# Optimization experiments

Measured on AMD Instinct MI355X. Metric: run time of the kernel, lower is better.

The kernel has to match this reference:

```python
"""One inference step (DEPTH layers) of a hybrid causal decoder with parallel gated branches.

Layer (pre-RMSNorm, plain residual adds):
  h  = x + 1/2 * SwiGLU_1(RMSNorm(x))                       # macaron half-step FFN (before mixing)
  u  = RMSNorm(h)                                           # shared normalised input of all mixers
  [B | C | V | Z | Gc | Gp] = u @ w_in                      # single combined input projection
  conv branch  : y_c = (B * conv3(C * V)) @ w_conv_out      # depthwise causal width-3 conv
  pool branch  : per group g (windows 2,4,8,16): trailing mean over k_g positions minus token,
                 per-group linear map 256->512, concat -> D_MODEL, per-channel scale
  merge        : m = sigmoid(Gc) * y_c + sigmoid(Gp) * y_p ; h = h + m @ w_o
  h  = h + 1/2 * SwiGLU_2(RMSNorm(h))                       # macaron half-step FFN (after mixing)
Final RMSNorm. 16 learned meta tokens are prepended to prompt sequences and dropped from y_prompt.

Inputs:
  x_prompt   (BATCH, SEQ, D_MODEL)          prompt tokens at positions 16..SEQ+15
  x_sample   (DEC_BATCH, DEC_SEQ, D_MODEL)  sample tokens at positions PAST_LEN..PAST_LEN+DEC_SEQ-1
  state_conv (DEPTH, DEC_BATCH, CONV_W-1, D_CONV)   last 2 pre-conv rows (C*V)
  state_pool (DEPTH, DEC_BATCH, MAX_WIN-1, D_POOL)  last 15 pooling-input rows (Z)
  weights (leading DEPTH axis for per-layer weights)
Output tuple:
  (y_prompt (BATCH, SEQ, D_MODEL),
   y_sample (DEC_BATCH, DEC_SEQ, D_MODEL),
   new_conv_prompt (DEPTH, BATCH, CONV_W-1, D_CONV),
   new_pool_prompt (DEPTH, BATCH, MAX_WIN-1, D_POOL),
   new_conv_sample (DEPTH, DEC_BATCH, CONV_W-1, D_CONV),
   new_pool_sample (DEPTH, DEC_BATCH, MAX_WIN-1, D_POOL))
"""
import jax, jax.numpy as jnp
from jax import lax

D_MODEL = 2048
BATCH = 4
SEQ = 2048
DEPTH = 1
DEC_BATCH = 128
DEC_SEQ = 8
PAST_LEN = 16384

N_META = 16
D_CONV = D_MODEL
CONV_W = 3
D_POOL = D_MODEL // 2
POOL_WINDOWS = (2, 4, 8, 16)
N_POOL_GROUPS = len(POOL_WINDOWS)
POOL_GROUP = D_POOL // N_POOL_GROUPS
POOL_OUT_GROUP = D_MODEL // N_POOL_GROUPS
MAX_WIN = max(POOL_WINDOWS)
D_FF = ((8 * D_MODEL // 3 + 255) // 256) * 256
D_IN = 3 * D_CONV + D_POOL + 2 * D_MODEL
SPLITS = (D_CONV, 2 * D_CONV, 3 * D_CONV, 3 * D_CONV + D_POOL, 3 * D_CONV + D_POOL + D_MODEL)
EPS = 1e-6


def _rmsnorm(x, g):
    xf = x.astype(jnp.float32)
    r = lax.rsqrt(jnp.mean(xf * xf, axis=-1, keepdims=True) + EPS)
    return (xf * r).astype(x.dtype) * g


def _swiglu(x, wg, wu, wd):
    return (jax.nn.silu(x @ wg) * (x @ wu)) @ wd


def _short_conv(z, buf, w):
    L = z.shape[1]
    zp = jnp.concatenate([buf.astype(z.dtype), z], axis=1)
    y = w[0] * zp[:, 0:L]
    for k in range(1, CONV_W):
        y = y + w[k] * zp[:, k:k + L]
    return y, zp[:, -(CONV_W - 1):]


def _multiscale_pool(z, buf, pos):
    L = z.shape[1]
    P = MAX_WIN - 1
    zp = jnp.concatenate([buf.astype(z.dtype), z], axis=1)
    cs = jnp.cumsum(zp.astype(jnp.float32), axis=1)
    cs = jnp.concatenate([jnp.zeros_like(cs[:, :1]), cs], axis=1)
    outs = []
    for g, k in enumerate(POOL_WINDOWS):
        c0, c1 = g * POOL_GROUP, (g + 1) * POOL_GROUP
        s = cs[:, P + 1:P + 1 + L, c0:c1] - cs[:, P + 1 - k:P + 1 - k + L, c0:c1]
        cnt = jnp.minimum(k, pos + 1).astype(jnp.float32)[None, :, None]
        outs.append(s / cnt - z[:, :, c0:c1].astype(jnp.float32))
    pooled = jnp.stack(outs, axis=2).astype(z.dtype)
    return pooled, zp[:, -P:]


def _layer(x, conv_buf, pool_buf, pos, norm_ffn1, w1g, w1u, w1d, norm_mix, w_in, conv_w,
           w_conv_out, w_pool_group, pool_scale, w_o, norm_ffn2, w2g, w2u, w2d):
    b, L, _ = x.shape
    h = x + 0.5 * _swiglu(_rmsnorm(x, norm_ffn1), w1g, w1u, w1d)
    u = _rmsnorm(h, norm_mix)
    proj = u @ w_in
    b_gate, c_gate, v, z_pool, g_conv, g_pool = jnp.split(proj, SPLITS, axis=-1)
    conv_y, conv_state = _short_conv(c_gate * v, conv_buf, conv_w)
    y_conv = (b_gate * conv_y) @ w_conv_out
    pooled, pool_state = _multiscale_pool(z_pool, pool_buf, pos)
    y_pool = jnp.einsum('blgc,gcd->blgd', pooled, w_pool_group).reshape(b, L, D_MODEL) * pool_scale
    merged = jax.nn.sigmoid(g_conv) * y_conv + jax.nn.sigmoid(g_pool) * y_pool
    h = h + merged @ w_o
    h = h + 0.5 * _swiglu(_rmsnorm(h, norm_ffn2), w2g, w2u, w2d)
    return h, conv_state, pool_state


def setup_inputs(seed: int = 0) -> dict:
    key = jax.random.key(seed)
    ks = jax.random.split(key, 24)
    f32 = jnp.float32

    def nrm(k, shape, fan_in):
        return jax.random.normal(k, shape, f32) * (fan_in ** -0.5)

    def gain(k, shape):
        return 1.0 + 0.02 * jax.random.normal(k, shape, f32)

    return {
        "x_prompt": jax.random.normal(ks[0], (BATCH, SEQ, D_MODEL), f32),
        "x_sample": jax.random.normal(ks[1], (DEC_BATCH, DEC_SEQ, D_MODEL), f32),
        "state_conv": jax.random.normal(ks[2], (DEPTH, DEC_BATCH, CONV_W - 1, D_CONV), f32),
        "state_pool": jax.random.normal(ks[3], (DEPTH, DEC_BATCH, MAX_WIN - 1, D_POOL), f32),
        "meta_tokens": jax.random.normal(ks[4], (N_META, D_MODEL), f32),
        "norm_ffn1": gain(ks[5], (DEPTH, D_MODEL)),
        "w_ffn1_gate": nrm(ks[6], (DEPTH, D_MODEL, D_FF), D_MODEL),
        "w_ffn1_up": nrm(ks[7], (DEPTH, D_MODEL, D_FF), D_MODEL),
        "w_ffn1_down": nrm(ks[8], (DEPTH, D_FF, D_MODEL), D_FF),
        "norm_mix": gain(ks[9], (DEPTH, D_MODEL)),
        "w_in": nrm(ks[10], (DEPTH, D_MODEL, D_IN), D_MODEL),
        "conv_w": nrm(ks[11], (DEPTH, CONV_W, D_CONV), CONV_W),
        "w_conv_out": nrm(ks[12], (DEPTH, D_CONV, D_MODEL), D_CONV),
        "w_pool_group": nrm(ks[13], (DEPTH, N_POOL_GROUPS, POOL_GROUP, POOL_OUT_GROUP), POOL_GROUP),
        "pool_scale": gain(ks[14], (DEPTH, D_MODEL)),
        "w_o": nrm(ks[15], (DEPTH, D_MODEL, D_MODEL), D_MODEL),
        "norm_ffn2": gain(ks[16], (DEPTH, D_MODEL)),
        "w_ffn2_gate": nrm(ks[17], (DEPTH, D_MODEL, D_FF), D_MODEL),
        "w_ffn2_up": nrm(ks[18], (DEPTH, D_MODEL, D_FF), D_MODEL),
        "w_ffn2_down": nrm(ks[19], (DEPTH, D_FF, D_MODEL), D_FF),
        "norm_final": gain(ks[20], (D_MODEL,)),
    }


def reference(x_prompt, x_sample, state_conv, state_pool, meta_tokens, norm_ffn1, w_ffn1_gate,
              w_ffn1_up, w_ffn1_down, norm_mix, w_in, conv_w, w_conv_out, w_pool_group,
              pool_scale, w_o, norm_ffn2, w_ffn2_gate, w_ffn2_up, w_ffn2_down, norm_final):
    meta = jnp.broadcast_to(meta_tokens.astype(x_prompt.dtype)[None], (BATCH, N_META, D_MODEL))
    hp = jnp.concatenate([meta, x_prompt], axis=1)
    pos_p = jnp.arange(N_META + SEQ, dtype=jnp.int32)
    pos_s = PAST_LEN + jnp.arange(DEC_SEQ, dtype=jnp.int32)
    hs = x_sample
    conv_p, pool_p, conv_s, pool_s = [], [], [], []
    for l in range(DEPTH):
        lw = (norm_ffn1[l], w_ffn1_gate[l], w_ffn1_up[l], w_ffn1_down[l], norm_mix[l], w_in[l],
              conv_w[l], w_conv_out[l], w_pool_group[l], pool_scale[l], w_o[l], norm_ffn2[l],
              w_ffn2_gate[l], w_ffn2_up[l], w_ffn2_down[l])
        zbuf_c = jnp.zeros((BATCH, CONV_W - 1, D_CONV), hp.dtype)
        zbuf_p = jnp.zeros((BATCH, MAX_WIN - 1, D_POOL), hp.dtype)
        hp, cp, pp = _layer(hp, zbuf_c, zbuf_p, pos_p, *lw)
        hs, cs_, ps_ = _layer(hs, state_conv[l], state_pool[l], pos_s, *lw)
        conv_p.append(cp)
        pool_p.append(pp)
        conv_s.append(cs_)
        pool_s.append(ps_)
    y_prompt = _rmsnorm(hp[:, N_META:], norm_final)
    y_sample = _rmsnorm(hs, norm_final)
    new_conv_prompt = jnp.stack(conv_p, axis=0)
    new_pool_prompt = jnp.stack(pool_p, axis=0)
    new_conv_sample = jnp.stack(conv_s, axis=0)
    new_pool_sample = jnp.stack(pool_s, axis=0)
    return (y_prompt, y_sample, new_conv_prompt, new_pool_prompt, new_conv_sample, new_pool_sample)
```

## Files before the change

### kernel.hip

```cpp
#include <hip/hip_runtime.h>
#include <hip/hip_cooperative_groups.h>
#include <cstdio>
#include <cstdint>
namespace cg = cooperative_groups;

namespace pg8 {
#define PG8_LAS __attribute__((address_space(3)))
typedef unsigned short bf16_t;
typedef short bf16x8 __attribute__((ext_vector_type(8)));
typedef float f32x4 __attribute__((ext_vector_type(4)));
typedef unsigned u32x4 __attribute__((ext_vector_type(4)));
constexpr int BM = 256, BK = 64, HALF = 128, HTB = HALF * BK * 2  , STAGE_BYTES = 8 * HTB, NXCD = 8, WGM = 8;

__host__ __device__ __forceinline__ int lds_byte(int r, int c) { const int st = (r >> 4) * 2 + (c >> 5), rr = r & 15, cc = c & 31, ob = rr * 64 + cc * 2; return st * 1024 + (ob ^ (((ob >> 9) & 1) << 5)); }
__host__ __device__ __forceinline__ void stage_rc(int b, int& R, int& C) { const int st = b / 1024, sb = b % 1024, swz = sb ^ (((sb >> 9) & 1) << 5); R = (st >> 1) * 16 + swz / 64; C = (st & 1) * 32 + (swz % 64) / 2; }
__host__ __device__ __forceinline__ int perm32(int rho) { const int n = rho >> 4, i = rho & 15; return 8 * (i >> 2) + 4 * n + (i & 3); }

struct Unit { int pm, pn; };
struct Gemm { const bf16_t* A; const bf16_t* Bt; int M, N, K, lda, ldb, agrp; };
__device__ __forceinline__ size_t acolb(const Gemm& g, const Unit& u) { return g.agrp ? (size_t)((u.pn >> 1) * 256) * 2 : (size_t)0; }

struct StaticOrder {
    int nM, nN, nwg, G, c;
    __host__ __device__ void init(int M, int N, int G_, int c_) { nM = M / BM; nN = N / BM; nwg = nM * nN; G = G_; c = c_; }
    __host__ __device__ bool next(int i, Unit& u) const {
        const long L = (long)i * G + c; if (L >= nwg) return false;
        int wgid = (int)L; { const int q = nwg / NXCD, r = nwg % NXCD, xcd = wgid % NXCD, off = wgid / NXCD; wgid = (xcd < r ? xcd * (q + 1) : r * (q + 1) + (xcd - r) * q) + off; }
        const int nig = WGM * nN, gid = wgid / nig, fm = gid * WGM, gsz = (nM - fm) < WGM ? (nM - fm) : WGM;
        u.pm = fm + ((wgid % nig) % gsz); u.pn = (wgid % nig) / gsz; return true;
    }
    __device__ __forceinline__ void a_ready(const Unit&) const {}
    __device__ __forceinline__ void done(const Unit&) const {}
};

__device__ __forceinline__ unsigned cvt_pk_bf16(float lo, float hi) { unsigned r; asm volatile("v_cvt_pk_bf16_f32 %0, %1, %2" : "=v"(r) : "v"(lo), "v"(hi)); return r; }
__device__ __forceinline__ float bf_lo(unsigned w) { return __uint_as_float(w << 16); }
__device__ __forceinline__ float bf_hi(unsigned w) { return __uint_as_float(w & 0xffff0000u); }
__device__ __forceinline__ float sigmoidf_(float x) { return __builtin_amdgcn_rcpf(1.0f + __builtin_amdgcn_exp2f(-1.4426950408889634f * x)); }
__device__ __forceinline__ u32x4 pack8(const f32x4& a, const f32x4& b) { u32x4 w; w.x = cvt_pk_bf16(a[0], a[1]); w.y = cvt_pk_bf16(a[2], a[3]); w.z = cvt_pk_bf16(b[0], b[1]); w.w = cvt_pk_bf16(b[2], b[3]); return w; }
__device__ __forceinline__ void unpack8(const u32x4& w, f32x4& a, f32x4& b) { a = (f32x4){bf_lo(w.x), bf_hi(w.x), bf_lo(w.y), bf_hi(w.y)}; b = (f32x4){bf_lo(w.z), bf_hi(w.z), bf_lo(w.w), bf_hi(w.w)}; }

struct EpiSwiglu {
    static constexpr bool PERM = true, AFTER_DRAIN = false;
    bf16_t* O; int ldc;
    __device__ __forceinline__ void operator()(const f32x4 (&acc)[2][2][4][2], const Unit& u, int wr, int wc, int fr, int fq) const {
        const int row0 = u.pm * BM + wr * 64 + fr, col0 = u.pn * HALF + wc * 32 + 8 * fq;
#pragma unroll
        for (int ai = 0; ai < 2; ++ai)
#pragma unroll
            for (int m = 0; m < 4; ++m) {
                f32x4 v[2];
#pragma unroll
                for (int n = 0; n < 2; ++n) { const f32x4 gt = acc[ai][0][m][n], up = acc[ai][1][m][n];
#pragma unroll
                    for (int e = 0; e < 4; ++e) v[n][e] = gt[e] * sigmoidf_(gt[e]) * up[e]; }
                *(u32x4*)(O + (size_t)(row0 + ai * HALF + m * 16) * ldc + col0) = pack8(v[0], v[1]);
            }
    }
};
struct EpiResid {
    static constexpr bool PERM = false, AFTER_DRAIN = false;
    float* H; int ldc; float s;
    __device__ __forceinline__ void operator()(const f32x4 (&acc)[2][2][4][2], const Unit& u, int wr, int wc, int fr, int fq) const {
        const int row0 = u.pm * BM + wr * 64 + fr, col0 = u.pn * BM + wc * 32 + 4 * fq;
#pragma unroll
        for (int ai = 0; ai < 2; ++ai)
#pragma unroll
            for (int m = 0; m < 4; ++m) { float* rowp = H + (size_t)(row0 + ai * HALF + m * 16) * ldc + col0;
#pragma unroll
                for (int bj = 0; bj < 2; ++bj)
#pragma unroll
                    for (int n = 0; n < 2; ++n) { f32x4* p = (f32x4*)(rowp + bj * HALF + n * 16); const f32x4 h = *p; *p = h + acc[ai][bj][m][n] * s; }
                if (m & 1) asm volatile("" ::: "memory"); }
    }
};
struct EpiProj {
    static constexpr bool PERM = true, AFTER_DRAIN = false;
    bf16_t *BG, *CV, *Z, *SGC, *SGP;
    __device__ __forceinline__ void operator()(const f32x4 (&acc)[2][2][4][2], const Unit& u, int wr, int wc, int fr, int fq) const {
        const int row0 = u.pm * BM + wr * 64 + fr, pn = u.pn;
        if (pn >= 8 && pn < 24) {
            const int col0 = (pn - 8) * HALF + wc * 32 + 8 * fq;
#pragma unroll
            for (int ai = 0; ai < 2; ++ai)
#pragma unroll
                for (int m = 0; m < 4; ++m)
                    *(u32x4*)(CV + (size_t)(row0 + ai * HALF + m * 16) * 2048 + col0) = pack8(acc[ai][0][m][0] * acc[ai][1][m][0], acc[ai][0][m][1] * acc[ai][1][m][1]);
        } else {
            bf16_t* base; int ld, ct; bool sg;
            if (pn < 8) { base = BG; ld = 2048; ct = pn; sg = false; }
            else if (pn < 28) { base = Z; ld = 1024; ct = pn - 24; sg = false; }
            else if (pn < 36) { base = SGC; ld = 2048; ct = pn - 28; sg = true; }
            else { base = SGP; ld = 2048; ct = pn - 36; sg = true; }
            const int col0 = ct * BM + wc * 32 + 8 * fq;
#pragma unroll
            for (int ai = 0; ai < 2; ++ai)
// ... 14 lines not shown
    __device__ __forceinline__ void operator()(const f32x4 (&acc)[2][2][4][2], const Unit& u, int wr, int wc, int fr, int fq) const {
        const int row0 = u.pm * BM + wr * 64 + fr, col0 = u.pn * BM + wc * 32 + 8 * fq;
#pragma unroll
        for (int ai = 0; ai < 2; ++ai)
#pragma unroll
            for (int m = 0; m < 4; ++m) { bf16_t* rowp = SGP + (size_t)(row0 + ai * HALF + m * 16) * 2048 + col0;
#pragma unroll
                for (int bj = 0; bj < 2; ++bj) { u32x4* p = (u32x4*)(rowp + bj * HALF); f32x4 g0, g1; unpack8(*p, g0, g1);
                    const f32x4 s0 = *(const f32x4*)(ps + col0 + bj * HALF), s1 = *(const f32x4*)(ps + col0 + bj * HALF + 4);
                    *p = pack8(g0 * s0 * acc[ai][bj][m][0], g1 * s1 * acc[ai][bj][m][1]); }
                asm volatile("" ::: "memory"); }
    }
};
struct EpiMerge {
    static constexpr bool PERM = true, AFTER_DRAIN = false;
    bf16_t* SGC; const bf16_t* MP;
    __device__ __forceinline__ void operator()(const f32x4 (&acc)[2][2][4][2], const Unit& u, int wr, int wc, int fr, int fq) const {
        const int row0 = u.pm * BM + wr * 64 + fr, col0 = u.pn * BM + wc * 32 + 8 * fq;
#pragma unroll
        for (int ai = 0; ai < 2; ++ai)
#pragma unroll
            for (int m = 0; m < 4; ++m) { const size_t off = (size_t)(row0 + ai * HALF + m * 16) * 2048 + col0;
#pragma unroll
                for (int bj = 0; bj < 2; ++bj) { u32x4* p = (u32x4*)(SGC + off + bj * HALF); f32x4 g0, g1, q0, q1; unpack8(*p, g0, g1); unpack8(*(const u32x4*)(MP + off + bj * HALF), q0, q1);
                    *p = pack8(g0 * acc[ai][bj][m][0] + q0, g1 * acc[ai][bj][m][1] + q1); }
                if (m & 1) asm volatile("" ::: "memory"); }
    }
};

template <class Epi, class Sched, bool ALIGN_EPI = false, bool SP2 = false>
__device__ __forceinline__ void gemm_phase(PG8_LAS unsigned char* lds, const Gemm g, const Sched& S, const Epi& E) {
    int tid_ = threadIdx.x; asm volatile("" : "+v"(tid_));
    const int tid = tid_, wid = __builtin_amdgcn_readfirstlane(tid >> 6), lane = tid & 63, wr = wid >> 2, wc = wid & 3, fr = lane & 15, fq = lane >> 4;
    const int K = g.K, nt = K / BK;
    unsigned voffA[2], voffB[2];
#pragma unroll
    for (int i = 0; i < 2; ++i) { int R, C; stage_rc(tid * 16 + i * 8192, R, C); const int Rb = Epi::PERM ? ((R & ~31) + perm32(R & 31)) : R;
        voffA[i] = (unsigned)(R * g.lda + C) * 2u; voffB[i] = (unsigned)(Rb * g.ldb + C) * 2u; }
    const size_t kstep = (size_t)(BK * 2);
    const size_t hstepA = (size_t)HALF * g.lda * 2, hstepB = (size_t)HALF * g.ldb * 2;
    const size_t tstepA = 2 * hstepA, tstepB = 2 * hstepB;
    const unsigned ldsw = (unsigned)wid * 1024u;
    const int aoff = lds_byte(wr * 64 + fr, fq * 8), boff = lds_byte(wc * 32 + fr, fq * 8);
#define PG8_SA(b, h) (((b) * 2 + (h)) * HTB)
#define PG8_SB(b, h) ((4 + (b) * 2 + (h)) * HTB)
#define PG8_STAGE(bufoff, gbase, voff) do { _Pragma("unroll") for (int _i = 0; _i < 2; ++_i) \
        __builtin_amdgcn_global_load_lds((const unsigned*)((const char*)(gbase) + (voff)[_i]), (PG8_LAS unsigned*)(lds + (bufoff) + ldsw + _i * 8192), 16, 0, 0); } while (0)
#define PG8_LDA(dst, b, h) do { _Pragma("unroll") for (int m = 0; m < 4; ++m) _Pragma("unroll") for (int k = 0; k < 2; ++k) dst[m][k] = *(const PG8_LAS bf16x8*)(lds + PG8_SA(b, h) + aoff + m * 2048 + k * 1024); } while (0)
#define PG8_LDB(dst, b, h) do { _Pragma("unroll") for (int n = 0; n < 2; ++n) _Pragma("unroll") for (int k = 0; k < 2; ++k) dst[n][k] = *(const PG8_LAS bf16x8*)(lds + PG8_SB(b, h) + boff + n * 2048 + k * 1024); } while (0)
#define PG8_MMA(ai, bj, At, Bt) do { __builtin_amdgcn_s_setprio(1); _Pragma("unroll") for (int m = 0; m < 4; ++m) _Pragma("unroll") for (int n = 0; n < 2; ++n) _Pragma("unroll") for (int k = 0; k < 2; ++k) \
        acc[ai][bj][m][n] = __builtin_amdgcn_mfma_f32_16x16x32_bf16(Bt[n][k], At[m][k], acc[ai][bj][m][n], 0, 0, 0); __builtin_amdgcn_s_setprio(0); } while (0)
#define PG8_WAIT_V(n) asm volatile("s_waitcnt vmcnt(" #n ")" ::: "memory")
#define PG8_WAIT_L(n) asm volatile("s_waitcnt lgkmcnt(" #n ")" ::: "memory")
#define PG8_BAR __builtin_amdgcn_s_barrier()
#define PG8_SCHED __builtin_amdgcn_sched_barrier(0)
    Unit cur, nxt; int ui = 0;
    if (!S.next(0, cur)) return;
    f32x4 acc[2][2][4][2];
#pragma unroll
    for (int a = 0; a < 2; ++a)
#pragma unroll
        for (int b = 0; b < 2; ++b)
#pragma unroll
            for (int m = 0; m < 4; ++m)
#pragma unroll
                for (int n = 0; n < 2; ++n) acc[a][b][m][n] = (f32x4){0.f, 0.f, 0.f, 0.f};
    bf16x8 At[4][2], B0[2][2], B1[2][2];
    const char* cA = (const char*)g.A + (size_t)cur.pm * tstepA + acolb(g, cur); const char* cB = (const char*)g.Bt + (size_t)cur.pn * tstepB;
    S.a_ready(cur);
    if constexpr (SP2) {
        PG8_STAGE(PG8_SB(0, 0), cB, voffB); PG8_STAGE(PG8_SB(0, 1), cB + hstepB, voffB); PG8_STAGE(PG8_SA(0, 0), cA, voffA); PG8_STAGE(PG8_SA(0, 1), cA + hstepA, voffA);
        if (wr == 1) PG8_BAR;
        PG8_WAIT_V(2); PG8_BAR;
        PG8_STAGE(PG8_SB(1, 0), cB + kstep, voffB); PG8_STAGE(PG8_SA(1, 0), cA + kstep, voffA); PG8_STAGE(PG8_SB(1, 1), cB + hstepB + kstep, voffB);
        PG8_WAIT_V(6); PG8_BAR;
    } else {
        PG8_STAGE(PG8_SB(0, 0), cB, voffB); PG8_STAGE(PG8_SA(0, 0), cA, voffA); PG8_STAGE(PG8_SB(0, 1), cB + hstepB, voffB); PG8_STAGE(PG8_SA(0, 1), cA + hstepA, voffA);
        if (wr == 1) PG8_BAR;
        PG8_WAIT_V(4); PG8_BAR;
        PG8_STAGE(PG8_SB(1, 0), cB + kstep, voffB); PG8_STAGE(PG8_SA(1, 0), cA + kstep, voffA); PG8_STAGE(PG8_SB(1, 1), cB + hstepB + kstep, voffB);
        PG8_WAIT_V(6); PG8_BAR;
    }
    for (;;) {
        const bool has_next = S.next(ui + 1, nxt);
        const char* nA = has_next ? (const char*)g.A + (size_t)nxt.pm * tstepA + acolb(g, nxt) : cA; const char* nB = has_next ? (const char*)g.Bt + (size_t)nxt.pn * tstepB : cB;
        for (int t = 0; t < nt; t += 2) {
            const bool last = (t == nt - 2);
            const char* a1 = cA + (size_t)(t + 1) * kstep;
            const char* a2 = last ? nA : cA + (size_t)(t + 2) * kstep; const char* b2 = last ? nB : cB + (size_t)(t + 2) * kstep;
            const char* a3 = a2 + kstep; const char* b3 = b2 + kstep;
            if (last && has_next) S.a_ready(nxt);
            if constexpr (SP2) {
            PG8_LDB(B0, 0, 0); PG8_LDB(B1, 0, 1); PG8_SCHED; PG8_LDA(At, 0, 0); PG8_STAGE(PG8_SA(1, 1), a1 + hstepA, voffA);
            PG8_WAIT_V(8); PG8_WAIT_L(0); PG8_BAR; PG8_MMA(0, 0, At, B0); PG8_MMA(0, 1, At, B1); PG8_BAR; PG8_SCHED;
            PG8_LDA(At, 0, 1); PG8_STAGE(PG8_SB(0, 0), b2, voffB); PG8_STAGE(PG8_SB(0, 1), b2 + hstepB, voffB); PG8_STAGE(PG8_SA(0, 0), a2, voffA);
            PG8_WAIT_V(8); PG8_WAIT_L(0); PG8_BAR; PG8_MMA(1, 0, At, B0); PG8_MMA(1, 1, At, B1); PG8_BAR; PG8_SCHED;
            PG8_LDB(B0, 1, 0); PG8_LDB(B1, 1, 1); PG8_SCHED; PG8_LDA(At, 1, 0); PG8_STAGE(PG8_SA(0, 1), a2 + hstepA, voffA);
            PG8_WAIT_V(8); PG8_WAIT_L(0); PG8_BAR; PG8_MMA(0, 0, At, B0); PG8_MMA(0, 1, At, B1); PG8_BAR; PG8_SCHED;
            PG8_LDA(At, 1, 1); PG8_STAGE(PG8_SB(1, 0), b3, voffB); PG8_STAGE(PG8_SB(1, 1), b3 + hstepB, voffB); PG8_STAGE(PG8_SA(1, 0), a3, voffA);
            PG8_WAIT_V(8); PG8_WAIT_L(0); PG8_BAR; PG8_MMA(1, 0, At, B0); PG8_MMA(1, 1, At, B1); PG8_BAR; PG8_SCHED;
            } else {
            PG8_LDB(B0, 0, 0); PG8_SCHED; PG8_LDA(At, 0, 0); PG8_STAGE(PG8_SA(1, 1), a1 + hstepA, voffA);
            PG8_WAIT_L(8); PG8_BAR; PG8_WAIT_L(0); PG8_MMA(0, 0, At, B0); PG8_BAR; PG8_SCHED;
            PG8_LDB(B1, 0, 1); PG8_STAGE(PG8_SB(0, 0), b2, voffB);
            PG8_BAR; PG8_WAIT_L(0); PG8_MMA(0, 1, At, B1); PG8_BAR;
            PG8_LDA(At, 0, 1); PG8_STAGE(PG8_SA(0, 0), a2, voffA);
            PG8_BAR; PG8_WAIT_L(0); PG8_MMA(1, 0, At, B0); PG8_BAR; PG8_SCHED;
            PG8_STAGE(PG8_SB(0, 1), b2 + hstepB, voffB);
            PG8_WAIT_V(6); PG8_BAR; PG8_MMA(1, 1, At, B1); PG8_BAR;
            PG8_LDB(B0, 1, 0); PG8_SCHED; PG8_LDA(At, 1, 0); PG8_STAGE(PG8_SA(0, 1), a2 + hstepA, voffA);
            PG8_WAIT_L(8); PG8_BAR; PG8_WAIT_L(0); PG8_MMA(0, 0, At, B0); PG8_BAR; PG8_SCHED;
            PG8_LDB(B1, 1, 1); PG8_STAGE(PG8_SB(1, 0), b3, voffB);
            PG8_BAR; PG8_WAIT_L(0); PG8_MMA(0, 1, At, B1); PG8_BAR;
            PG8_LDA(At, 1, 1); PG8_STAGE(PG8_SA(1, 0), a3, voffA);
            PG8_BAR; PG8_WAIT_L(0); PG8_MMA(1, 0, At, B0); PG8_BAR; PG8_SCHED;
            PG8_STAGE(PG8_SB(1, 1), b3 + hstepB, voffB);
            PG8_WAIT_V(6); PG8_BAR; PG8_MMA(1, 1, At, B1); PG8_BAR;
            }
// ... 78 lines not shown
}
__device__ __forceinline__ const float* src_row(const Args& a, int r) {
    if (r < MP_ROWS) { const int b = r / LP, t = r - b * LP; return t < NMETA ? a.meta + (size_t)t * DM : a.x_prompt + ((size_t)b * SEQ + (t - NMETA)) * DM; }
    if (r < MREAL) return a.x_sample + (size_t)(r - MP_ROWS) * DM;
    return nullptr;
}
__device__ __forceinline__ void p0_transpose_item(const float* W, int N, bf16* WT, int K, int k0, int n0, int drow0, LAS float* scr, int lane) {
    const int lr = lane >> 4, lc = (lane & 15) * 4;
    f32x4 v[16];
#pragma unroll
    for (int i = 0; i < 16; ++i) v[i] = *(const f32x4*)(W + (size_t)(k0 + 4 * i + lr) * N + n0 + lc);
#pragma unroll
    for (int i = 0; i < 16; ++i) { LAS float* s = scr + (4 * i + lr) * 65 + lc; s[0] = v[i].x; s[1] = v[i].y; s[2] = v[i].z; s[3] = v[i].w; }
    LDS_WAIT(); asm volatile("" ::: "memory");
    const int c = lane & 7;
#pragma unroll
    for (int j = 0; j < 8; ++j) { const int n = (lane >> 3) + 8 * j; const LAS float* s = scr + (8 * c) * 65 + n;
        v4u o; o.x = pk2(s[0 * 65], s[1 * 65]); o.y = pk2(s[2 * 65], s[3 * 65]); o.z = pk2(s[4 * 65], s[5 * 65]); o.w = pk2(s[6 * 65], s[7 * 65]);
        *(v4u*)(WT + (size_t)(drow0 + n) * K + k0 + 8 * c) = o; }
    LDS_WAIT(); asm volatile("" ::: "memory");
}
__device__ __forceinline__ bool p0_job(int& r, const float* W, int K, int N, bf16* WT, int kind, int roff, LAS float* scr, int lane) {
    const int nb = N / 64, items = (K / 64) * nb;
    if (r >= items) { r -= items; return false; }
    const int kb = r / nb, n0 = (r % nb) * 64;
    int d;
    if (kind == 0) d = roff + n0;
    else if (kind == 1) d = (n0 >> 7) * 256 + (n0 & 127);
    else if (kind == 2) d = (n0 >> 7) * 256 + 128 + (n0 & 127);
    else { if (n0 < 2048 || n0 >= 6144) d = n0; else if (n0 < 4096) { const int j = n0 - 2048; d = 2048 + (j >> 7) * 256 + (j & 127); } else { const int j = n0 - 4096; d = 2048 + (j >> 7) * 256 + 128 + (j & 127); } }
    p0_transpose_item(W, N, WT, K, kb * 64, n0, d, scr, lane);
    return true;
}
__device__ __forceinline__ void rms_row_bf16(const float* xrow, const float* g, bf16* orow, float* hcopy, int lane) {
    f32x4 v[8]; float s = 0.f;
    if (xrow) {
#pragma unroll
        for (int j = 0; j < 8; ++j) { v[j] = ((const f32x4*)xrow)[lane + 64 * j]; s += (v[j].x * v[j].x + v[j].y * v[j].y) + (v[j].z * v[j].z + v[j].w * v[j].w); }
    } else {
#pragma unroll
        for (int j = 0; j < 8; ++j) v[j] = (f32x4){0.f, 0.f, 0.f, 0.f};
    }
    const float r = 1.0f / sqrtf(wave_sum(s) * (1.0f / DM) + EPS);
#pragma unroll
    for (int j = 0; j < 8; ++j) {
        if (hcopy) ((f32x4*)hcopy)[lane + 64 * j] = v[j];
        const f32x4 gg = ((const f32x4*)g)[lane + 64 * j];
        const unsigned lo = pk2(v[j].x * r * gg.x, v[j].y * r * gg.y), hi = pk2(v[j].z * r * gg.z, v[j].w * r * gg.w);
        ((unsigned long long*)orow)[lane + 64 * j] = (unsigned long long)lo | ((unsigned long long)hi << 32);
    }
}
__device__ __forceinline__ void load8_bf16(const bf16* p, float (&o)[8]) { const v4u w = *(const v4u*)p; o[0] = pg8::bf_lo(w.x); o[1] = pg8::bf_hi(w.x); o[2] = pg8::bf_lo(w.y); o[3] = pg8::bf_hi(w.y); o[4] = pg8::bf_lo(w.z); o[5] = pg8::bf_hi(w.z); o[6] = pg8::bf_lo(w.w); o[7] = pg8::bf_hi(w.w); }
__device__ __forceinline__ void load8_f32(const float* p, float (&o)[8]) { const f32x4 a = ((const f32x4*)p)[0], b = ((const f32x4*)p)[1]; o[0] = a.x; o[1] = a.y; o[2] = a.z; o[3] = a.w; o[4] = b.x; o[5] = b.y; o[6] = b.z; o[7] = b.w; }
__device__ __forceinline__ void store8_f32(float* p, const float (&o)[8]) { ((f32x4*)p)[0] = (f32x4){o[0], o[1], o[2], o[3]}; ((f32x4*)p)[1] = (f32x4){o[4], o[5], o[6], o[7]}; }


#define XB_TMO      128
#define XB_XCNT(j)  (256  + 64 * (j))
#define XB_XSUB(j)  (1280 + 64 * (j))
#define XB_XGEN(j)  (2304 + 64 * (j))
#define XB_TOP      3328
#define XB_TOPGEN   3392
#define XCD_BAR_WORDS 3456
#define XB_SPIN_CAP (1u << 18)

__device__ __forceinline__ unsigned xb_ld(unsigned* p)              { return __hip_atomic_load(p, __ATOMIC_RELAXED, __HIP_MEMORY_SCOPE_AGENT); }
__device__ __forceinline__ unsigned xb_add(unsigned* p, unsigned v) { return __hip_atomic_fetch_add(p, v, __ATOMIC_RELAXED, __HIP_MEMORY_SCOPE_AGENT); }
__device__ __forceinline__ unsigned xb_xcc_id() { return (unsigned)__builtin_amdgcn_s_getreg((3 << 11) | 20) & 0xFu; }
#define XB_SPIN(cond, bar) do { unsigned _sp = 0; while (cond) { __builtin_amdgcn_s_sleep(1); \
    if ((++_sp & 255u) == 0u) { if (xb_ld(&(bar)[XB_TMO])) break; if (_sp > XB_SPIN_CAP) { atomicAdd(&(bar)[XB_TMO], 1u); break; } } } } while (0)

// ... 33 lines not shown
        const unsigned gen = old / nloc;
        if (old + 1u == (gen + 1u) * nloc) {
            __builtin_amdgcn_fence(__ATOMIC_RELEASE, "agent");
            asm volatile("s_waitcnt vmcnt(0)" ::: "memory");
            const unsigned og = xb_add(&bar[XB_TOP], 1u);
            const unsigned tg = og / nx;
            if (og + 1u == (tg + 1u) * nx) xb_add(&bar[XB_TOPGEN], 1u);
            else XB_SPIN(xb_ld(&bar[XB_TOPGEN]) == tg, bar);
            __builtin_amdgcn_fence(__ATOMIC_ACQUIRE, "agent");
            xb_add(&bar[XB_XGEN(b.x)], 1u);
            asm volatile("s_waitcnt vmcnt(0)" ::: "memory");
        } else {
            XB_SPIN(xb_ld(&bar[XB_XGEN(b.x)]) == gen, bar);
            __builtin_amdgcn_fence(__ATOMIC_ACQUIRE, "agent");
            asm volatile("s_waitcnt vmcnt(0)" ::: "memory");
        }
    }
    __syncthreads();
}

__global__ void __launch_bounds__(NWAVES * 64) fwd_megakernel(Args a) {
    extern __shared__ __attribute__((aligned(16))) unsigned char lds_raw[];
    cg::grid_group grid = cg::this_grid();
    LAS unsigned char* lds = (LAS unsigned char*)lds_raw;
    const int tid = threadIdx.x, lane = tid & 63, wave = __builtin_amdgcn_readfirstlane(tid >> 6);
    const int G = gridDim.x, bx = blockIdx.x;
    const int gw = bx * NWAVES + wave, NGW = G * NWAVES;
    unsigned char* ws = a.ws;
    bf16 *W1GU = (bf16*)(ws + WS_W1GU), *W1D = (bf16*)(ws + WS_W1D), *WIN = (bf16*)(ws + WS_WIN), *WCO = (bf16*)(ws + WS_WCO), *WPG = (bf16*)(ws + WS_WPG), *WO = (bf16*)(ws + WS_WO),
         *W2GU = (bf16*)(ws + WS_W2GU), *W2D = (bf16*)(ws + WS_W2D);
    float* H = (float*)(ws + WS_H);
    bf16 *ACT = (bf16*)(ws + WS_R), *BG = (bf16*)(ws + WS_BG), *CV = (bf16*)(ws + WS_CV), *SGC = (bf16*)(ws + WS_SGC), *SGP = (bf16*)(ws + WS_SGP), *Z = (bf16*)(ws + WS_Z), *PL = (bf16*)(ws + WS_PL);
    bf16 *XN1 = (bf16*)(ws + WS_XN1), *XN = (bf16*)(ws + WS_W1GU);
    volatile LAS unsigned* MISC = (volatile LAS unsigned*)(lds + LDS_BYTES - 128);
    if (tid < 32) MISC[tid] = 0u;
    unsigned* barw = (unsigned*)ws;
    if (bx == 0) for (int i = tid; i < XCD_BAR_WORDS; i += NWAVES * 64) __hip_atomic_store(barw + i, 0u, __ATOMIC_RELAXED, __HIP_MEMORY_SCOPE_AGENT);
    __syncthreads();

    {
        LAS float* scr = (LAS float*)(lds + wave * 16640);
        constexpr int IT_GU = (DM / 64) * (DFF / 64), IT_D = (DFF / 64) * (DM / 64), IT_IN = (DM / 64) * (DIN / 64), IT_SQ = (DM / 64) * (DM / 64), IT_PG = (256 / 64) * (512 / 64);
        constexpr int NITEMS = 4 * IT_GU + 2 * IT_D + IT_IN + 2 * IT_SQ + 4 * IT_PG;
        for (int it = gw; it < NITEMS; it += NGW) {
            int r = it;
            if (p0_job(r, a.w1g, DM, DFF, W1GU, 1, 0, scr, lane)) continue;
            if (p0_job(r, a.w1u, DM, DFF, W1GU, 2, 0, scr, lane)) continue;
            if (p0_job(r, a.w1d, DFF, DM, W1D, 0, 0, scr, lane)) continue;
            if (p0_job(r, a.w_in, DM, DIN, WIN, 3, 0, scr, lane)) continue;
            if (p0_job(r, a.w_conv_out, DM, DM, WCO, 0, 0, scr, lane)) continue;
            if (p0_job(r, a.w_o, DM, DM, WO, 0, 0, scr, lane)) continue;
            if (p0_job(r, a.w2g, DM, DFF, W2GU, 1, 0, scr, lane)) continue;
            if (p0_job(r, a.w2u, DM, DFF, W2GU, 2, 0, scr, lane)) continue;
            if (p0_job(r, a.w2d, DFF, DM, W2D, 0, 0, scr, lane)) continue;
            if (p0_job(r, a.w_pool + 0 * 256 * 512, 256, 512, WPG, 0, 0, scr, lane)) continue;
            if (p0_job(r, a.w_pool + 1 * 256 * 512, 256, 512, WPG, 0, 512, scr, lane)) continue;
            if (p0_job(r, a.w_pool + 2 * 256 * 512, 256, 512, WPG, 0, 1024, scr, lane)) continue;
            p0_job(r, a.w_pool + 3 * 256 * 512, 256, 512, WPG, 0, 1536, scr, lane);
        }
        for (int m = gw; m < MPAD; m += NGW) rms_row_bf16(src_row(a, m), a.norm_ffn1, XN1 + (size_t)m * DM, H + (size_t)m * DM, lane);
    }
    grid.sync();
    const XcdBarrier bar = xcd_barrier_post(barw, MISC + 8);

    {
        pg8::Gemm g{XN1, W1GU, MPAD, 2 * DFF, DM, DM, DM, 0}; pg8::StaticOrder S; S.init(MPAD, 2 * DFF, G, bx);
        pg8::EpiSwiglu E{ACT, DFF};
        pg8::gemm_phase<pg8::EpiSwiglu, pg8::StaticOrder, true, true>(lds, g, S, E);
    }
    xcd_barrier(bar);
    {
        pg8::Gemm g{ACT, W1D, MPAD, DM, DFF, DFF, DFF, 0}; pg8::StaticOrder S; S.init(MPAD, DM, G, bx);
        pg8::EpiResid E{H, DM, 0.5f};
        pg8::gemm_phase<pg8::EpiResid, pg8::StaticOrder, true, true>(lds, g, S, E);
    }
    xcd_barrier(bar);
    for (int m = gw; m < MPAD; m += NGW) rms_row_bf16(H + (size_t)m * DM, a.norm_mix, XN + (size_t)m * DM, nullptr, lane);
    xcd_barrier(bar);
    {
        pg8::Gemm g{XN, WIN, MPAD, DIN, DM, DM, DM, 0}; pg8::StaticOrder S; S.init(MPAD, DIN, G, bx);
        pg8::EpiProj E{BG, CV, Z, SGC, SGP};
        pg8::gemm_phase<pg8::EpiProj, pg8::StaticOrder, true, true>(lds, g, S, E);
    }
    xcd_barrier(bar);
    for (int m = gw; m < MREAL; m += NGW) {
        const bool smp = m >= MP_ROWS;
        int sq, t, L;
        if (smp) { sq = (m - MP_ROWS) >> 3; t = (m - MP_ROWS) & 7; L = DECS; } else { sq = m / LP; t = m - sq * LP; L = LP; }
        const float* sc = a.state_conv + (size_t)sq * 2 * DM;
        const float* sp = a.state_pool + (size_t)sq * 15 * DPOOL;
        float* ncv = (t >= L - 2) ? (smp ? a.out + O_NCS + ((size_t)sq * 2 + (t - (L - 2))) * DM : a.out + O_NCP + ((size_t)sq * 2 + (t - (L - 2))) * DM) : nullptr;
#pragma unroll 1
        for (int j = 0; j < 4; ++j) {
            const int col = 512 * j + 8 * lane;
            float c0[8], c1[8], c2[8], bg[8], w0[8], w1[8], w2[8], o[8];
            load8_bf16(CV + (size_t)m * DM + col, c2);
            if (t >= 1) load8_bf16(CV + (size_t)(m - 1) * DM + col, c1); else if (smp) load8_f32(sc + (size_t)1 * DM + col, c1); else {
#pragma unroll
                for (int e = 0; e < 8; ++e) c1[e] = 0.f; }
            if (t >= 2) load8_bf16(CV + (size_t)(m - 2) * DM + col, c0); else if (smp) load8_f32(sc + (size_t)t * DM + col, c0); else {
#pragma unroll
                for (int e = 0; e < 8; ++e) c0[e] = 0.f; }
            load8_bf16(BG + (size_t)m * DM + col, bg);
            load8_f32(a.conv_w + col, w0); load8_f32(a.conv_w + DM + col, w1); load8_f32(a.conv_w + 2 * DM + col, w2);
#pragma unroll
            for (int e = 0; e < 8; ++e) o[e] = bg[e] * (w0[e] * c0[e] + w1[e] * c1[e] + w2[e] * c2[e]);
            v4u w; w.x = pk2(o[0], o[1]); w.y = pk2(o[2], o[3]); w.z = pk2(o[4], o[5]); w.w = pk2(o[6], o[7]);
            *(v4u*)(BG + (size_t)m * DM + col) = w;
            if (ncv) store8_f32(ncv + col, c2);
        }
        float* npp = nullptr;
        if (smp) npp = a.out + O_NPS + ((size_t)sq * 15 + 7 + t) * DPOOL; else if (t >= L - 15) npp = a.out + O_NPP + ((size_t)sq * 15 + (t - (L - 15))) * DPOOL;
#pragma unroll 1
        for (int j = 0; j < 2; ++j) {
            const int col = 512 * j + 8 * lane, gq = col >> 8, k = 2 << gq, kmax = j ? 16 : 4;
            float z0[8], s[8], zi[8];
            load8_bf16(Z + (size_t)m * DPOOL + col, z0);
#pragma unroll
            for (int e = 0; e < 8; ++e) s[e] = z0[e];
#pragma unroll 1
            for (int i = 1; i < kmax; ++i) {
                if (t - i >= 0) load8_bf16(Z + (size_t)(m - i) * DPOOL + col, zi);
                else if (smp) load8_f32(sp + (size_t)(15 + t - i) * DPOOL + col, zi);
                else break;
                if (i < k) {
#pragma unroll
                    for (int e = 0; e < 8; ++e) s[e] += zi[e]; }
            }
            const int cnt = smp ? k : (k < t + 1 ? k : t + 1);
            const float inv = 1.0f / (float)cnt;
            float o[8];
#pragma unroll
            for (int e = 0; e < 8; ++e) o[e] = s[e] * inv - z0[e];
            v4u w; w.x = pk2(o[0], o[1]); w.y = pk2(o[2], o[3]); w.z = pk2(o[4], o[5]); w.w = pk2(o[6], o[7]);
            *(v4u*)(PL + (size_t)m * DPOOL + col) = w;
            if (npp) store8_f32(npp + col, z0);
            if (smp && t < 7) { float q[8]; load8_f32(sp + (size_t)(8 + t) * DPOOL + col, q); store8_f32(a.out + O_NPS + ((size_t)sq * 15 + t) * DPOOL + col, q); }
        }
    }
    xcd_barrier(bar);
    {
        pg8::Gemm g{PL, WPG, MPAD, DM, 256, DPOOL, 256, 1}; pg8::StaticOrder S; S.init(MPAD, DM, G, bx);
        pg8::EpiPool E{SGP, a.pool_scale};
        pg8::gemm_phase<pg8::EpiPool, pg8::StaticOrder, true, true>(lds, g, S, E);
    }
    __syncthreads();
    {
        pg8::Gemm g{BG, WCO, MPAD, DM, DM, DM, DM, 0}; pg8::StaticOrder S; S.init(MPAD, DM, G, bx);
        pg8::EpiMerge E{SGC, SGP};
        pg8::gemm_phase<pg8::EpiMerge, pg8::StaticOrder, true, true>(lds, g, S, E);
    }
    xcd_barrier(bar);
    {
        pg8::Gemm g{SGC, WO, MPAD, DM, DM, DM, DM, 0}; pg8::StaticOrder S; S.init(MPAD, DM, G, bx);
        pg8::EpiResid E{H, DM, 1.0f};
        pg8::gemm_phase<pg8::EpiResid, pg8::StaticOrder, true, true>(lds, g, S, E);
    }
    xcd_barrier(bar);
    for (int m = gw; m < MPAD; m += NGW) rms_row_bf16(H + (size_t)m * DM, a.norm_ffn2, XN + (size_t)m * DM, nullptr, lane);
    xcd_barrier(bar);
    {
        pg8::Gemm g{XN, W2GU, MPAD, 2 * DFF, DM, DM, DM, 0}; pg8::StaticOrder S; S.init(MPAD, 2 * DFF, G, bx);
        pg8::EpiSwiglu E{ACT, DFF};
        pg8::gemm_phase<pg8::EpiSwiglu, pg8::StaticOrder, true, true>(lds, g, S, E);
    }
    xcd_barrier(bar);
    {
        pg8::Gemm g{ACT, W2D, MPAD, DM, DFF, DFF, DFF, 0}; pg8::StaticOrder S; S.init(MPAD, DM, G, bx);
        pg8::EpiResid E{H, DM, 0.5f};
        pg8::gemm_phase<pg8::EpiResid, pg8::StaticOrder, true, true>(lds, g, S, E);
    }
    xcd_barrier(bar);
    for (int m = gw; m < MREAL; m += NGW) {
        float* dst;
        if (m < MP_ROWS) { const int b = m / LP, t = m - b * LP; if (t < NMETA) continue; dst = a.out + O_YP + ((size_t)b * SEQ + (t - NMETA)) * DM; }
        else dst = a.out + O_YS + (size_t)(m - MP_ROWS) * DM;
        const float* hr = H + (size_t)m * DM;
        f32x4 v[8]; float s = 0.f;
#pragma unroll
        for (int j = 0; j < 8; ++j) { v[j] = ((const f32x4*)hr)[lane + 64 * j]; s += (v[j].x * v[j].x + v[j].y * v[j].y) + (v[j].z * v[j].z + v[j].w * v[j].w); }
        const float r = 1.0f / sqrtf(wave_sum(s) * (1.0f / DM) + EPS);
#pragma unroll
        for (int j = 0; j < 8; ++j) { const f32x4 gg = ((const f32x4*)a.norm_final)[lane + 64 * j]; ((f32x4*)dst)[lane + 64 * j] = v[j] * r * gg; }
    }
}

extern "C" void kernel_launch(void* const* d_in, const int* in_sizes, int n_in, void* d_out, int out_size, void* d_ws, size_t ws_size, hipStream_t stream) {
    static int grid = 0;
    if (grid == 0) {
        if (n_in != 21 || (size_t)out_size != O_END || ws_size < WS_END) { fprintf(stderr, "kernel_launch: unexpected shapes: n_in %d out %d ws %zu (need %zu)\n", n_in, out_size, ws_size, (size_t)WS_END); grid = -1; return; }
        int dev = 0, cus = 0, per_cu = 0;
        hipGetDevice(&dev); hipDeviceGetAttribute(&cus, hipDeviceAttributeMultiprocessorCount, dev);
        if (hipFuncSetAttribute((const void*)fwd_megakernel, hipFuncAttributeMaxDynamicSharedMemorySize, LDS_BYTES) != hipSuccess) { fprintf(stderr, "kernel_launch: hipFuncSetAttribute failed\n"); grid = -1; return; }
        if (hipOccupancyMaxActiveBlocksPerMultiprocessor(&per_cu, (const void*)fwd_megakernel, NWAVES * 64, LDS_BYTES) != hipSuccess || per_cu < 1) { fprintf(stderr, "kernel_launch: occupancy query failed (%d)\n", per_cu); (void)hipGetLastError(); per_cu = 1; }
        grid = cus * 1;
        fprintf(stderr, "kernel_launch: grid %d (cus %d, per_cu %d)\n", grid, cus, per_cu);
    }
    if (grid < 0) return;
    Args a{};
    a.x_prompt = (const float*)d_in[0]; a.x_sample = (const float*)d_in[1]; a.state_conv = (const float*)d_in[2]; a.state_pool = (const float*)d_in[3]; a.meta = (const float*)d_in[4];
    a.norm_ffn1 = (const float*)d_in[5]; a.w1g = (const float*)d_in[6]; a.w1u = (const float*)d_in[7]; a.w1d = (const float*)d_in[8]; a.norm_mix = (const float*)d_in[9]; a.w_in = (const float*)d_in[10];
    a.conv_w = (const float*)d_in[11]; a.w_conv_out = (const float*)d_in[12]; a.w_pool = (const float*)d_in[13]; a.pool_scale = (const float*)d_in[14]; a.w_o = (const float*)d_in[15];
    a.norm_ffn2 = (const float*)d_in[16]; a.w2g = (const float*)d_in[17]; a.w2u = (const float*)d_in[18]; a.w2d = (const float*)d_in[19]; a.norm_final = (const float*)d_in[20];
    a.out = (float*)d_out; a.ws = (unsigned char*)d_ws;
    void* args[] = {&a};
    hipError_t e = hipLaunchCooperativeKernel((const void*)fwd_megakernel, dim3(grid), dim3(NWAVES * 64), args, LDS_BYTES, stream);
    if (e != hipSuccess) fprintf(stderr, "kernel_launch: cooperative launch failed: %s (grid %d)\n", hipGetErrorString(e), grid);
}
```

Baseline: 2.147 ms.

## Split-K the tail M-tiles of residual GEMMs across idle workgroups

Adds a TailOrder scheduler for the three N=DM residual GEMMs. Each workgroup first takes one full output tile, then the leftover row tiles (pm>=32) are split along K into 6 chunks spread over 240 workgroups. Partial sums go to an fp32 slab buffer, and the following RMSNorm passes add them back into H. The aim is to remove the wave-quantisation tail where a second round of tiles ran on only a few CUs. The cost is extra slab traffic and reduction work in the norm passes, plus reuse of the SGP workspace as the slab.

```diff
diff --git a/kernel.hip b/kernel.hip
--- a/kernel.hip
+++ b/kernel.hip
@@ -16,18 +16,30 @@
 __host__ __device__ __forceinline__ void stage_rc(int b, int& R, int& C) { const int st = b / 1024, sb = b % 1024, swz = sb ^ (((sb >> 9) & 1) << 5); R = (st >> 1) * 16 + swz / 64; C = (st & 1) * 32 + (swz % 64) / 2; }
 __host__ __device__ __forceinline__ int perm32(int rho) { const int n = rho >> 4, i = rho & 15; return 8 * (i >> 2) + 4 * n + (i & 3); }
 
-struct Unit { int pm, pn; };
+struct Unit { int pm, pn, kt0, nkt, slab; };
 struct Gemm { const bf16_t* A; const bf16_t* Bt; int M, N, K, lda, ldb, agrp; };
 __device__ __forceinline__ size_t acolb(const Gemm& g, const Unit& u) { return g.agrp ? (size_t)((u.pn >> 1) * 256) * 2 : (size_t)0; }
 
 struct StaticOrder {
-    int nM, nN, nwg, G, c;
-    __host__ __device__ void init(int M, int N, int G_, int c_) { nM = M / BM; nN = N / BM; nwg = nM * nN; G = G_; c = c_; }
+    int nM, nN, nwg, G, c, nt;
+    __host__ __device__ void init(int M, int N, int K, int G_, int c_) { nM = M / BM; nN = N / BM; nwg = nM * nN; G = G_; c = c_; nt = K / BK; }
     __host__ __device__ bool next(int i, Unit& u) const {
         const long L = (long)i * G + c; if (L >= nwg) return false;
         int wgid = (int)L; { const int q = nwg / NXCD, r = nwg % NXCD, xcd = wgid % NXCD, off = wgid / NXCD; wgid = (xcd < r ? xcd * (q + 1) : r * (q + 1) + (xcd - r) * q) + off; }
         const int nig = WGM * nN, gid = wgid / nig, fm = gid * WGM, gsz = (nM - fm) < WGM ? (nM - fm) : WGM;
-        u.pm = fm + ((wgid % nig) % gsz); u.pn = (wgid % nig) / gsz; return true;
+        u.pm = fm + ((wgid % nig) % gsz); u.pn = (wgid % nig) / gsz; u.kt0 = 0; u.nkt = nt; u.slab = -1; return true;
+    }
+    __device__ __forceinline__ void a_ready(const Unit&) const {}
+    __device__ __forceinline__ void done(const Unit&) const {}
+};
+struct TailOrder {
+    int c, nt;
+    __host__ __device__ void init(int K, int c_) { c = c_; nt = K / BK; }
+    __host__ __device__ bool next(int i, Unit& u) const {
+        if (i == 0) { const int x = c & 7, idx = c >> 3; u.pm = 4 * x + (idx >> 3); u.pn = idx & 7; u.kt0 = 0; u.nkt = nt; u.slab = -1; return true; }
+        if (i == 1 && c < 240) { const int j = c / 6, ch = c - 6 * j, np = nt >> 1, base = np / 6, rem = np % 6, p0 = ch * base + (ch < rem ? ch : rem), pc = base + (ch < rem ? 1 : 0);
+            u.pm = 32 + (j >> 3); u.pn = j & 7; u.kt0 = 2 * p0; u.nkt = 2 * pc; u.slab = c; return true; }
+        return false;
     }
     __device__ __forceinline__ void a_ready(const Unit&) const {}
     __device__ __forceinline__ void done(const Unit&) const {}
@@ -60,8 +72,20 @@
 };
 struct EpiResid {
     static constexpr bool PERM = false, AFTER_DRAIN = false;
-    float* H; int ldc; float s;
+    float* H; int ldc; float s; float* SL;
     __device__ __forceinline__ void operator()(const f32x4 (&acc)[2][2][4][2], const Unit& u, int wr, int wc, int fr, int fq) const {
+        if (u.slab >= 0) {
+            float* base = SL + (size_t)u.slab * (BM * BM) + (size_t)(wr * 64 + fr) * BM + wc * 32 + 4 * fq;
+#pragma unroll
+            for (int ai = 0; ai < 2; ++ai)
+#pragma unroll
+                for (int m = 0; m < 4; ++m)
+#pragma unroll
+                    for (int bj = 0; bj < 2; ++bj)
+#pragma unroll
+                        for (int n = 0; n < 2; ++n) *(f32x4*)(base + (size_t)(ai * HALF + m * 16) * BM + bj * HALF + n * 16) = acc[ai][bj][m][n];
+            return;
+        }
         const int row0 = u.pm * BM + wr * 64 + fr, col0 = u.pn * BM + wc * 32 + 4 * fq;
 #pragma unroll
         for (int ai = 0; ai < 2; ++ai)
@@ -142,7 +166,7 @@
 __device__ __forceinline__ void gemm_phase(PG8_LAS unsigned char* lds, const Gemm g, const Sched& S, const Epi& E) {
     int tid_ = threadIdx.x; asm volatile("" : "+v"(tid_));
     const int tid = tid_, wid = __builtin_amdgcn_readfirstlane(tid >> 6), lane = tid & 63, wr = wid >> 2, wc = wid & 3, fr = lane & 15, fq = lane >> 4;
-    const int K = g.K, nt = K / BK;
+
     unsigned voffA[2], voffB[2];
 #pragma unroll
     for (int i = 0; i < 2; ++i) { int R, C; stage_rc(tid * 16 + i * 8192, R, C); const int Rb = Epi::PERM ? ((R & ~31) + perm32(R & 31)) : R;
@@ -176,7 +200,7 @@
 #pragma unroll
                 for (int n = 0; n < 2; ++n) acc[a][b][m][n] = (f32x4){0.f, 0.f, 0.f, 0.f};
     bf16x8 At[4][2], B0[2][2], B1[2][2];
-    const char* cA = (const char*)g.A + (size_t)cur.pm * tstepA + acolb(g, cur); const char* cB = (const char*)g.Bt + (size_t)cur.pn * tstepB;
+    const char* cA = (const char*)g.A + (size_t)cur.pm * tstepA + acolb(g, cur) + (size_t)cur.kt0 * kstep; const char* cB = (const char*)g.Bt + (size_t)cur.pn * tstepB + (size_t)cur.kt0 * kstep;
     S.a_ready(cur);
     if constexpr (SP2) {
         PG8_STAGE(PG8_SB(0, 0), cB, voffB); PG8_STAGE(PG8_SB(0, 1), cB + hstepB, voffB); PG8_STAGE(PG8_SA(0, 0), cA, voffA); PG8_STAGE(PG8_SA(0, 1), cA + hstepA, voffA);
@@ -193,7 +217,8 @@
     }
     for (;;) {
         const bool has_next = S.next(ui + 1, nxt);
-        const char* nA = has_next ? (const char*)g.A + (size_t)nxt.pm * tstepA + acolb(g, nxt) : cA; const char* nB = has_next ? (const char*)g.Bt + (size_t)nxt.pn * tstepB : cB;
+        const char* nA = has_next ? (const char*)g.A + (size_t)nxt.pm * tstepA + acolb(g, nxt) + (size_t)nxt.kt0 * kstep : cA; const char* nB = has_next ? (const char*)g.Bt + (size_t)nxt.pn * tstepB + (size_t)nxt.kt0 * kstep : cB;
+        const int nt = cur.nkt;
         for (int t = 0; t < nt; t += 2) {
             const bool last = (t == nt - 2);
             const char* a1 = cA + (size_t)(t + 1) * kstep;
@@ -338,11 +363,24 @@
     p0_transpose_item(W, N, WT, K, kb * 64, n0, d, scr, lane);
     return true;
 }
-__device__ __forceinline__ void rms_row_bf16(const float* xrow, const float* g, bf16* orow, float* hcopy, int lane) {
+__device__ __forceinline__ f32x4 slab_sum(const float* SL, int m, int j, int lane) {
+    const float* p = SL + (size_t)(((m >> 8) - 32) * 8 + j) * 6 * 65536 + (size_t)(m & 255) * 256 + 4 * lane;
+    f32x4 a = *(const f32x4*)p;
+#pragma unroll
+    for (int ch = 1; ch < 6; ++ch) a += *(const f32x4*)(p + (size_t)ch * 65536);
+    return a;
+}
+__device__ __forceinline__ void rms_row_bf16(const float* xrow, const float* g, bf16* orow, float* hcopy, int lane, const float* SL = nullptr, float sc = 0.f, int m = 0) {
     f32x4 v[8]; float s = 0.f;
     if (xrow) {
+        if (SL && m >= 8192) {
+            hcopy = (float*)xrow;
+#pragma unroll
+            for (int j = 0; j < 8; ++j) { v[j] = ((const f32x4*)xrow)[lane + 64 * j] + slab_sum(SL, m, j, lane) * sc; s += (v[j].x * v[j].x + v[j].y * v[j].y) + (v[j].z * v[j].z + v[j].w * v[j].w); }
+        } else {
 #pragma unroll
         for (int j = 0; j < 8; ++j) { v[j] = ((const f32x4*)xrow)[lane + 64 * j]; s += (v[j].x * v[j].x + v[j].y * v[j].y) + (v[j].z * v[j].z + v[j].w * v[j].w); }
+        }
     } else {
 #pragma unroll
         for (int j = 0; j < 8; ++j) v[j] = (f32x4){0.f, 0.f, 0.f, 0.f};
@@ -442,6 +480,7 @@
     float* H = (float*)(ws + WS_H);
     bf16 *ACT = (bf16*)(ws + WS_R), *BG = (bf16*)(ws + WS_BG), *CV = (bf16*)(ws + WS_CV), *SGC = (bf16*)(ws + WS_SGC), *SGP = (bf16*)(ws + WS_SGP), *Z = (bf16*)(ws + WS_Z), *PL = (bf16*)(ws + WS_PL);
     bf16 *XN1 = (bf16*)(ws + WS_XN1), *XN = (bf16*)(ws + WS_W1GU);
+    float* SLAB = (float*)(ws + WS_SGP);
     volatile LAS unsigned* MISC = (volatile LAS unsigned*)(lds + LDS_BYTES - 128);
     if (tid < 32) MISC[tid] = 0u;
     unsigned* barw = (unsigned*)ws;
@@ -474,21 +513,21 @@
     const XcdBarrier bar = xcd_barrier_post(barw, MISC + 8);
 
     {
-        pg8::Gemm g{XN1, W1GU, MPAD, 2 * DFF, DM, DM, DM, 0}; pg8::StaticOrder S; S.init(MPAD, 2 * DFF, G, bx);
+        pg8::Gemm g{XN1, W1GU, MPAD, 2 * DFF, DM, DM, DM, 0}; pg8::StaticOrder S; S.init(MPAD, 2 * DFF, DM, G, bx);
         pg8::EpiSwiglu E{ACT, DFF};
         pg8::gemm_phase<pg8::EpiSwiglu, pg8::StaticOrder, true, true>(lds, g, S, E);
     }
     xcd_barrier(bar);
     {
-        pg8::Gemm g{ACT, W1D, MPAD, DM, DFF, DFF, DFF, 0}; pg8::StaticOrder S; S.init(MPAD, DM, G, bx);
-        pg8::EpiResid E{H, DM, 0.5f};
-        pg8::gemm_phase<pg8::EpiResid, pg8::StaticOrder, true, true>(lds, g, S, E);
-    }
-    xcd_barrier(bar);
-    for (int m = gw; m < MPAD; m += NGW) rms_row_bf16(H + (size_t)m * DM, a.norm_mix, XN + (size_t)m * DM, nullptr, lane);
-    xcd_barrier(bar);
-    {
-        pg8::Gemm g{XN, WIN, MPAD, DIN, DM, DM, DM, 0}; pg8::StaticOrder S; S.init(MPAD, DIN, G, bx);
+        pg8::Gemm g{ACT, W1D, MPAD, DM, DFF, DFF, DFF, 0}; pg8::TailOrder S; S.init(DFF, bx);
+        pg8::EpiResid E{H, DM, 0.5f, SLAB};
+        pg8::gemm_phase<pg8::EpiResid, pg8::TailOrder, true, true>(lds, g, S, E);
+    }
+    xcd_barrier(bar);
+    for (int m = gw; m < MPAD; m += NGW) rms_row_bf16(H + (size_t)m * DM, a.norm_mix, XN + (size_t)m * DM, nullptr, lane, SLAB, 0.5f, m);
+    xcd_barrier(bar);
+    {
+        pg8::Gemm g{XN, WIN, MPAD, DIN, DM, DM, DM, 0}; pg8::StaticOrder S; S.init(MPAD, DIN, DM, G, bx);
         pg8::EpiProj E{BG, CV, Z, SGC, SGP};
         pg8::gemm_phase<pg8::EpiProj, pg8::StaticOrder, true, true>(lds, g, S, E);
     }
@@ -550,35 +589,35 @@
     }
     xcd_barrier(bar);
     {
-        pg8::Gemm g{PL, WPG, MPAD, DM, 256, DPOOL, 256, 1}; pg8::StaticOrder S; S.init(MPAD, DM, G, bx);
+        pg8::Gemm g{PL, WPG, MPAD, DM, 256, DPOOL, 256, 1}; pg8::StaticOrder S; S.init(MPAD, DM, 256, G, bx);
         pg8::EpiPool E{SGP, a.pool_scale};
         pg8::gemm_phase<pg8::EpiPool, pg8::StaticOrder, true, true>(lds, g, S, E);
     }
     __syncthreads();
     {
-        pg8::Gemm g{BG, WCO, MPAD, DM, DM, DM, DM, 0}; pg8::StaticOrder S; S.init(MPAD, DM, G, bx);
+        pg8::Gemm g{BG, WCO, MPAD, DM, DM, DM, DM, 0}; pg8::StaticOrder S; S.init(MPAD, DM, DM, G, bx);
         pg8::EpiMerge E{SGC, SGP};
         pg8::gemm_phase<pg8::EpiMerge, pg8::StaticOrder, true, true>(lds, g, S, E);
     }
     xcd_barrier(bar);
     {
-        pg8::Gemm g{SGC, WO, MPAD, DM, DM, DM, DM, 0}; pg8::StaticOrder S; S.init(MPAD, DM, G, bx);
-        pg8::EpiResid E{H, DM, 1.0f};
-        pg8::gemm_phase<pg8::EpiResid, pg8::StaticOrder, true, true>(lds, g, S, E);
-    }
-    xcd_barrier(bar);
-    for (int m = gw; m < MPAD; m += NGW) rms_row_bf16(H + (size_t)m * DM, a.norm_ffn2, XN + (size_t)m * DM, nullptr, lane);
-    xcd_barrier(bar);
-    {
-        pg8::Gemm g{XN, W2GU, MPAD, 2 * DFF, DM, DM, DM, 0}; pg8::StaticOrder S; S.init(MPAD, 2 * DFF, G, bx);
+        pg8::Gemm g{SGC, WO, MPAD, DM, DM, DM, DM, 0}; pg8::TailOrder S; S.init(DM, bx);
+        pg8::EpiResid E{H, DM, 1.0f, SLAB};
+        pg8::gemm_phase<pg8::EpiResid, pg8::TailOrder, true, true>(lds, g, S, E);
+    }
+    xcd_barrier(bar);
+    for (int m = gw; m < MPAD; m += NGW) rms_row_bf16(H + (size_t)m * DM, a.norm_ffn2, XN + (size_t)m * DM, nullptr, lane, SLAB, 1.0f, m);
+    xcd_barrier(bar);
+    {
+        pg8::Gemm g{XN, W2GU, MPAD, 2 * DFF, DM, DM, DM, 0}; pg8::StaticOrder S; S.init(MPAD, 2 * DFF, DM, G, bx);
         pg8::EpiSwiglu E{ACT, DFF};
         pg8::gemm_phase<pg8::EpiSwiglu, pg8::StaticOrder, true, true>(lds, g, S, E);
     }
     xcd_barrier(bar);
     {
-        pg8::Gemm g{ACT, W2D, MPAD, DM, DFF, DFF, DFF, 0}; pg8::StaticOrder S; S.init(MPAD, DM, G, bx);
-        pg8::EpiResid E{H, DM, 0.5f};
-        pg8::gemm_phase<pg8::EpiResid, pg8::StaticOrder, true, true>(lds, g, S, E);
+        pg8::Gemm g{ACT, W2D, MPAD, DM, DFF, DFF, DFF, 0}; pg8::TailOrder S; S.init(DFF, bx);
+        pg8::EpiResid E{H, DM, 0.5f, SLAB};
+        pg8::gemm_phase<pg8::EpiResid, pg8::TailOrder, true, true>(lds, g, S, E);
     }
     xcd_barrier(bar);
     for (int m = gw; m < MREAL; m += NGW) {
@@ -588,7 +627,7 @@
         const float* hr = H + (size_t)m * DM;
         f32x4 v[8]; float s = 0.f;
 #pragma unroll
-        for (int j = 0; j < 8; ++j) { v[j] = ((const f32x4*)hr)[lane + 64 * j]; s += (v[j].x * v[j].x + v[j].y * v[j].y) + (v[j].z * v[j].z + v[j].w * v[j].w); }
+        for (int j = 0; j < 8; ++j) { v[j] = ((const f32x4*)hr)[lane + 64 * j]; if (m >= 8192) v[j] += slab_sum(SLAB, m, j, lane) * 0.5f; s += (v[j].x * v[j].x + v[j].y * v[j].y) + (v[j].z * v[j].z + v[j].w * v[j].w); }
         const float r = 1.0f / sqrtf(wave_sum(s) * (1.0f / DM) + EPS);
 #pragma unroll
         for (int j = 0; j < 8; ++j) { const f32x4 gg = ((const f32x4*)a.norm_final)[lane + 64 * j]; ((f32x4*)dst)[lane + 64 * j] = v[j] * r * gg; }
```

Result: faster. 2.038 ms (-5.1%).
